# Kernel tuning notes

Hardware: AMD Instinct MI355X
Metric: run time of the kernel (lower is better)

The kernel has to match this reference:

```python
import jax, jax.numpy as jnp
from jax import lax

D_MODEL = 1024
BATCH = 2
SEQ = 16384
DEPTH = 2
DEC_BATCH = 8
DEC_SEQ = 4096

N_EVEN = (DEPTH + 1) // 2
N_ODD = DEPTH // 2
EPS = 1e-6

D_RNN = D_MODEL // 2
RG_HEADS = 8
RG_HEAD_DIM = D_RNN // RG_HEADS
RG_CONV = 4
RG_C = 8.0
MLA_HEADS = 8
Q_LORA = D_MODEL // 4
KV_LORA = D_MODEL // 8
QK_NOPE = 64
QK_ROPE = 32
V_DIM = 64
QK_DIM = QK_NOPE + QK_ROPE
ROPE_THETA = 10000.0
Q_BLOCK = 128
AB_IN = 2 * D_RNN + Q_LORA + KV_LORA + QK_ROPE
AB_OUT = D_RNN + MLA_HEADS * V_DIM
D_CONV = D_MODEL
C_CONV = 3
PEER_HEADS = 8
N_KEYS = 128
N_EXPERTS = N_KEYS * N_KEYS
PEER_TOPK = 16
D_KEY = 256
PEER_CHUNK = 128


def rms_norm(x, g):
    xf = x.astype(jnp.float32)
    y = xf * lax.rsqrt(jnp.mean(xf * xf, axis=-1, keepdims=True) + EPS)
    return (y * g.astype(jnp.float32)).astype(x.dtype)


def depthwise_conv(x, w, pad):
    return lax.conv_general_dilated(x, w[:, None, :].astype(x.dtype), window_strides=(1,), padding=[pad],
                                    dimension_numbers=('NWC', 'WIO', 'NWC'), feature_group_count=x.shape[-1])


def _lin_combine(e1, e2):
    a1, b1 = e1
    a2, b2 = e2
    return a1 * a2, a2 * b1 + b2


def rg_lru_scan(xc, wa, ba, wx, bx, lam):
    b_, s_, _ = xc.shape
    xh = xc.reshape(b_, s_, RG_HEADS, RG_HEAD_DIM)
    r = jax.nn.sigmoid(jnp.einsum('bshi,hij->bshj', xh, wa.astype(jnp.float32)).reshape(b_, s_, D_RNN) + ba.astype(jnp.float32))
    i = jax.nn.sigmoid(jnp.einsum('bshi,hij->bshj', xh, wx.astype(jnp.float32)).reshape(b_, s_, D_RNN) + bx.astype(jnp.float32))
    log_a = -RG_C * r * jax.nn.softplus(-lam.astype(jnp.float32))
    a = jnp.exp(log_a)
    b = jnp.sqrt(-jnp.expm1(2.0 * log_a)) * (i * xc)
    _, h = lax.associative_scan(_lin_combine, (a, b), axis=1)
    return h


def rope_tables(s_):
    inv = 1.0 / (ROPE_THETA ** (jnp.arange(0, QK_ROPE, 2, dtype=jnp.float32) / QK_ROPE))
    ang = jnp.arange(s_, dtype=jnp.float32)[:, None] * inv[None, :]
    return jnp.cos(ang), jnp.sin(ang)


def apply_rope(t, cos, sin):
    half = QK_ROPE // 2
    nope = t[..., :QK_NOPE]
    rot = t[..., QK_NOPE:].astype(jnp.float32)
    r1, r2 = rot[..., :half], rot[..., half:]
    c = cos[None, :, None, :]
    s = sin[None, :, None, :]
    rot = jnp.concatenate([r1 * c - r2 * s, r2 * c + r1 * s], axis=-1)
    return jnp.concatenate([nope, rot.astype(t.dtype)], axis=-1)


def block_attention(q, k, v):
    b_, s_, h_, dq = q.shape
    nb = s_ // Q_BLOCK
    qb = q.reshape(b_, nb, Q_BLOCK, h_, dq).transpose(1, 0, 2, 3, 4)
    scale = QK_DIM ** -0.5

    def one(qblk):
        s = jnp.einsum('bqhd,bkhd->bhqk', qblk, k).astype(jnp.float32) * scale
        p = jax.nn.softmax(s, axis=-1).astype(v.dtype)
        return jnp.einsum('bhqk,bkhd->bqhd', p, v)

    o = lax.map(one, qb)
    return o.transpose(1, 0, 2, 3, 4).reshape(b_, s_, h_ * V_DIM)


def mixer_ab(h, w_in, conv_w, conv_b, rg_wa, rg_ba, rg_wx, rg_bx, rg_lam,
             q_norm, w_uq, kv_norm, w_ukv, qn_q, qn_k, w_out):
    b_, s_, _ = h.shape
    z = h @ w_in
    cuts = [D_RNN, 2 * D_RNN, 2 * D_RNN + Q_LORA, 2 * D_RNN + Q_LORA + KV_LORA]
    xr, yr, q_lat, kv_lat, k_rope = jnp.split(z, cuts, axis=-1)
    xr = depthwise_conv(xr, conv_w, (2, 1)) + conv_b
    xf = xr.astype(jnp.float32)
    h_fw = rg_lru_scan(xf, rg_wa[0], rg_ba[0], rg_wx[0], rg_bx[0], rg_lam[0])
    h_bw = jnp.flip(rg_lru_scan(jnp.flip(xf, axis=1), rg_wa[1], rg_ba[1], rg_wx[1], rg_bx[1], rg_lam[1]), axis=1)
    rg_out = (h_fw + h_bw).astype(h.dtype) * jax.nn.gelu(yr)
    q = (rms_norm(q_lat, q_norm) @ w_uq).reshape(b_, s_, MLA_HEADS, QK_DIM)
    kv = (rms_norm(kv_lat, kv_norm) @ w_ukv).reshape(b_, s_, MLA_HEADS, QK_NOPE + V_DIM)
    k_nope, v = kv[..., :QK_NOPE], kv[..., QK_NOPE:]
    k = jnp.concatenate([k_nope, jnp.broadcast_to(k_rope[:, :, None, :], (b_, s_, MLA_HEADS, QK_ROPE))], axis=-1)
    q = rms_norm(q, qn_q)
    k = rms_norm(k, qn_k)
    cos, sin = rope_tables(s_)
    q = apply_rope(q, cos, sin)
    k = apply_rope(k, cos, sin)
    attn = block_attention(q, k, v)
    return jnp.concatenate([rg_out, attn], axis=-1) @ w_out


def mixer_c(h, w_in, conv_w, w_out):
    z = h @ w_in
    bg, cg, xin = jnp.split(z, 3, axis=-1)
    y = bg * depthwise_conv(cg * xin, conv_w, (1, 1))
    return y @ w_out


def peer(h, wq, k1, k2, u, v):
    b_, s_, d = h.shape
    t = b_ * s_
    hf = h.reshape(t, d)
    q = (hf @ wq).reshape(t, PEER_HEADS, D_KEY).astype(jnp.float32)
    half = D_KEY // 2
    s1 = jnp.einsum('thd,nd->thn', q[..., :half], k1.astype(jnp.float32))
    s2 = jnp.einsum('thd,nd->thn', q[..., half:], k2.astype(jnp.float32))
    v1, i1 = lax.top_k(s1, PEER_TOPK)
    v2, i2 = lax.top_k(s2, PEER_TOPK)
    cand = (v1[..., :, None] + v2[..., None, :]).reshape(t, PEER_HEADS, PEER_TOPK * PEER_TOPK)
    vs, j = lax.top_k(cand, PEER_TOPK)
    e1 = jnp.take_along_axis(i1, j // PEER_TOPK, axis=-1)
    e2 = jnp.take_along_axis(i2, j % PEER_TOPK, axis=-1)
    idx = e1 * N_KEYS + e2
    g = jax.nn.softmax(vs, axis=-1).astype(h.dtype)
    nc = t // PEER_CHUNK

    def chunk(args):
        xc, ic, gc = args
        act = jax.nn.gelu(jnp.einsum('chkd,cd->chk', u[ic], xc)) * gc
        return jnp.einsum('chk,chkd->cd', act, v[ic])

    out = lax.map(chunk, (hf.reshape(nc, PEER_CHUNK, d),
                          idx.reshape(nc, PEER_CHUNK, PEER_HEADS, PEER_TOPK),
                          g.reshape(nc, PEER_CHUNK, PEER_HEADS, PEER_TOPK)))
    return out.reshape(b_, s_, d)


def trunk(x, c, p):
    for i in range(DEPTH):
        mod = jax.nn.silu(c) @ p['ada_w'][i] + p['ada_b'][i]
        sh1, sc1, g1, sh2, sc2, g2 = jnp.split(mod[:, None, :], 6, axis=-1)
        h = rms_norm(x, p['norm1_g'][i]) * (1.0 + sc1) + sh1
        if i % 2 == 0:
            j = i // 2
            m = mixer_ab(h, p['ab_w_in'][j], p['rg_conv_w'][j], p['rg_conv_b'][j], p['rg_wa'][j], p['rg_ba'][j],
                         p['rg_wx'][j], p['rg_bx'][j], p['rg_lambda'][j], p['mla_q_norm'][j], p['mla_w_uq'][j],
                         p['mla_kv_norm'][j], p['mla_w_ukv'][j], p['mla_qn_q'][j], p['mla_qn_k'][j], p['ab_w_out'][j])
        else:
            j = i // 2
            m = mixer_c(h, p['c_w_in'][j], p['c_conv_w'][j], p['c_w_out'][j])
        x = x + g1 * m
        h = rms_norm(x, p['norm2_g'][i]) * (1.0 + sc2) + sh2
        x = x + g2 * peer(h, p['peer_wq'][i], p['peer_k1'][i], p['peer_k2'][i], p['peer_u'][i], p['peer_v'][i])
    return x


def setup_inputs(seed: int = 0) -> dict:
    key = jax.random.key(seed)
    keys = iter(jax.random.split(key, 64))
    f32 = jnp.float32

    def nrm(shape, scale):
        return jax.random.normal(next(keys), shape, f32) * scale

    def gain(shape):
        return 1.0 + nrm(shape, 0.05)

    u_lam = jax.random.uniform(next(keys), (N_EVEN, 2, D_RNN), f32, 0.9, 0.999)
    a0 = u_lam ** (1.0 / RG_C)
    rg_lambda = jnp.log(a0) - jnp.log1p(-a0)
    return {
        'x_prompt': nrm((BATCH, SEQ, D_MODEL), 1.0),
        'x_sample': nrm((DEC_BATCH, DEC_SEQ, D_MODEL), 1.0),
        'c_prompt': nrm((BATCH, D_MODEL), 1.0),
        'c_sample': nrm((DEC_BATCH, D_MODEL), 1.0),
        'ada_w': nrm((DEPTH, D_MODEL, 6 * D_MODEL), 0.02),
        'ada_b': nrm((DEPTH, 6 * D_MODEL), 0.01),
        'norm1_g': gain((DEPTH, D_MODEL)),
        'norm2_g': gain((DEPTH, D_MODEL)),
        'ab_w_in': nrm((N_EVEN, D_MODEL, AB_IN), D_MODEL ** -0.5),
        'rg_conv_w': nrm((N_EVEN, RG_CONV, D_RNN), RG_CONV ** -0.5),
        'rg_conv_b': nrm((N_EVEN, D_RNN), 0.01),
        'rg_wa': nrm((N_EVEN, 2, RG_HEADS, RG_HEAD_DIM, RG_HEAD_DIM), RG_HEAD_DIM ** -0.5),
        'rg_ba': nrm((N_EVEN, 2, D_RNN), 0.01),
        'rg_wx': nrm((N_EVEN, 2, RG_HEADS, RG_HEAD_DIM, RG_HEAD_DIM), RG_HEAD_DIM ** -0.5),
        'rg_bx': nrm((N_EVEN, 2, D_RNN), 0.01),
        'rg_lambda': rg_lambda,
        'mla_q_norm': gain((N_EVEN, Q_LORA)),
        'mla_w_uq': nrm((N_EVEN, Q_LORA, MLA_HEADS * QK_DIM), Q_LORA ** -0.5),
        'mla_kv_norm': gain((N_EVEN, KV_LORA)),
        'mla_w_ukv': nrm((N_EVEN, KV_LORA, MLA_HEADS * (QK_NOPE + V_DIM)), KV_LORA ** -0.5),
        'mla_qn_q': gain((N_EVEN, QK_DIM)),
        'mla_qn_k': gain((N_EVEN, QK_DIM)),
        'ab_w_out': nrm((N_EVEN, AB_OUT, D_MODEL), AB_OUT ** -0.5),
        'c_w_in': nrm((N_ODD, D_MODEL, 3 * D_CONV), D_MODEL ** -0.5),
        'c_conv_w': nrm((N_ODD, C_CONV, D_CONV), C_CONV ** -0.5),
        'c_w_out': nrm((N_ODD, D_CONV, D_MODEL), D_CONV ** -0.5),
        'peer_wq': nrm((DEPTH, D_MODEL, PEER_HEADS * D_KEY), D_MODEL ** -0.5),
        'peer_k1': nrm((DEPTH, N_KEYS, D_KEY // 2), (D_KEY // 2) ** -0.5),
        'peer_k2': nrm((DEPTH, N_KEYS, D_KEY // 2), (D_KEY // 2) ** -0.5),
        'peer_u': nrm((DEPTH, N_EXPERTS, D_MODEL), D_MODEL ** -0.5),
        'peer_v': nrm((DEPTH, N_EXPERTS, D_MODEL), PEER_HEADS ** -0.5),
    }


def reference(x_prompt, x_sample, c_prompt, c_sample, ada_w, ada_b, norm1_g, norm2_g, ab_w_in, rg_conv_w, rg_conv_b,
              rg_wa, rg_ba, rg_wx, rg_bx, rg_lambda, mla_q_norm, mla_w_uq, mla_kv_norm, mla_w_ukv, mla_qn_q, mla_qn_k,
              ab_w_out, c_w_in, c_conv_w, c_w_out, peer_wq, peer_k1, peer_k2, peer_u, peer_v):
    p = dict(ada_w=ada_w, ada_b=ada_b, norm1_g=norm1_g, norm2_g=norm2_g, ab_w_in=ab_w_in, rg_conv_w=rg_conv_w,
             rg_conv_b=rg_conv_b, rg_wa=rg_wa, rg_ba=rg_ba, rg_wx=rg_wx, rg_bx=rg_bx, rg_lambda=rg_lambda,
             mla_q_norm=mla_q_norm, mla_w_uq=mla_w_uq, mla_kv_norm=mla_kv_norm, mla_w_ukv=mla_w_ukv,
             mla_qn_q=mla_qn_q, mla_qn_k=mla_qn_k, ab_w_out=ab_w_out, c_w_in=c_w_in, c_conv_w=c_conv_w,
             c_w_out=c_w_out, peer_wq=peer_wq, peer_k1=peer_k1, peer_k2=peer_k2, peer_u=peer_u, peer_v=peer_v)
    y_prompt = trunk(x_prompt, c_prompt, p)
    y_sample = trunk(x_sample, c_sample, p)
    return (y_prompt, y_sample)
```

## Files before the change

kernel.hip:

```cpp
#include <hip/hip_runtime.h>
#include <hip/hip_cooperative_groups.h>
#include <cstdio>
#include <cstdint>
namespace cg = cooperative_groups;

typedef unsigned short bf16_t;
using bf16x8 = __attribute__((ext_vector_type(8))) short;
using bf16x4 = __attribute__((ext_vector_type(4))) short;
using f32x16 = __attribute__((ext_vector_type(16))) float;

#define T_TOK 65536
#define EPSN 1e-6f

struct Params {
  const float* in[31];
  float* out;
  unsigned char* ws;
};

constexpr size_t MBY = (size_t)1 << 20;
constexpr size_t OFF_WIN = 0;
constexpr size_t OFF_WUQ = OFF_WIN + (size_t)1536 * 1024 * 2;
constexpr size_t OFF_WUKV = OFF_WUQ + (size_t)768 * 256 * 2;
constexpr size_t OFF_WGATE = OFF_WUKV + (size_t)1024 * 128 * 2;
constexpr size_t OFF_WOUT = OFF_WGATE + (size_t)16 * 128 * 64 * 2;
constexpr size_t OFF_WCIN = OFF_WOUT + (size_t)1024 * 1024 * 2;
constexpr size_t OFF_WCOUT = OFF_WCIN + (size_t)3072 * 1024 * 2;
constexpr size_t OFF_WPQ = OFF_WCOUT + (size_t)1024 * 1024 * 2;
constexpr size_t OFF_KEYS = OFF_WPQ + (size_t)2 * 2048 * 1024 * 2;
constexpr size_t OFF_MOD = OFF_KEYS + (size_t)4 * 128 * 128 * 2;
constexpr size_t OFF_C8 = OFF_MOD + (size_t)2 * 10 * 6144 * 4;
constexpr size_t OFF_RSTDQ = OFF_C8 + 4096;
constexpr size_t OFF_RSTDKV = OFF_RSTDQ + (size_t)T_TOK * 4;
constexpr size_t OFF_AGGA = OFF_RSTDKV + (size_t)T_TOK * 4;
constexpr size_t OFF_AGGB = OFF_AGGA + 2 * MBY;
constexpr size_t OFF_CARRY = OFF_AGGB + 2 * MBY;
constexpr size_t OFF_CNT = OFF_CARRY + 2 * MBY;
static_assert(OFF_CNT + 4096 < 40 * MBY, "small region overflow");
constexpr size_t OFF_H = 40 * MBY;
constexpr size_t OFF_R1 = 168 * MBY;
constexpr size_t OFF_Z2 = OFF_R1 + 128 * MBY;
constexpr size_t OFF_XC = OFF_R1 + 180 * MBY;
constexpr size_t OFF_B = 424 * MBY;
constexpr size_t OFF_VT = OFF_B + 96 * MBY;
constexpr size_t OFF_UT = OFF_B;
constexpr size_t OFF_VTAB = OFF_B + 32 * MBY;
constexpr size_t OFF_IDX = OFF_B + 64 * MBY;
constexpr size_t OFF_GW = OFF_B + 96 * MBY;
constexpr size_t WS_NEED = 584 * MBY;

#define LDS_BYTES 73728

__device__ __forceinline__ float bf2f(unsigned short h) { return __uint_as_float(((unsigned)h) << 16); }
__device__ __forceinline__ unsigned short f2bf(float f) {
  unsigned u = __float_as_uint(f);
  u += 0x7fffu + ((u >> 16) & 1u);
  return (unsigned short)(u >> 16);
}
typedef __bf16 hwbf16x2 __attribute__((ext_vector_type(2)));
typedef float f32x2 __attribute__((ext_vector_type(2)));
__device__ __forceinline__ unsigned pack2(float a, float b) {
  f32x2 v = {a, b};
  hwbf16x2 r = __builtin_convertvector(v, hwbf16x2);
  return *(unsigned*)&r;
}
__device__ __forceinline__ float lo2f(unsigned u) { return __uint_as_float(u << 16); }
__device__ __forceinline__ float hi2f(unsigned u) { return __uint_as_float(u & 0xffff0000u); }
__device__ __forceinline__ float gelu_t(float x) {
  float u = 0.7978845608f * (x + 0.044715f * x * x * x);
  float t = 1.f - 2.f / (1.f + __expf(2.f * u));
  return 0.5f * x * (1.f + t);
}
__device__ __forceinline__ float sigmoid_f(float x) { return 1.f / (1.f + __expf(-x)); }
__device__ __forceinline__ float wave_sum(float v) {
#pragma unroll
  for (int o = 32; o > 0; o >>= 1) v += __shfl_xor(v, o);
  return v;
}
struct SeqInfo { int b, s0, S; };
__device__ __forceinline__ SeqInfo seq_of(int t) {
  SeqInfo r;
  if (t < 32768) { r.b = t >> 14; r.s0 = r.b << 14; r.S = 16384; }
  else { int u = (t - 32768) >> 12; r.b = 2 + u; r.s0 = 32768 + (u << 12); r.S = 4096; }
  return r;
}
__device__ __forceinline__ const float* xin_row(const Params& p, int t) {
  return t < 32768 ? p.in[0] + (size_t)t * 1024 : p.in[1] + (size_t)(t - 32768) * 1024;
}

__device__ __forceinline__ void gemm_tile(const bf16_t* __restrict__ A, int lda, const bf16_t* __restrict__ B, int ldb,
                                          int K, f32x16 (&acc)[2][2], bf16_t* sm) {
  const int tid = threadIdx.x, lane = tid & 63, wave = tid >> 6, wm = wave >> 1, wn = wave & 1;
  const int lr = tid >> 3, lc = (tid & 7) * 8;
  uint4 ra[4], rb[4];
  const bf16_t* Ap = A + (size_t)lr * lda + lc;
  const bf16_t* Bp = B + (size_t)lr * ldb + lc;
#pragma unroll
  for (int i = 0; i < 4; i++) {
    ra[i] = *(const uint4*)(Ap + (size_t)(i * 32) * lda);
    rb[i] = *(const uint4*)(Bp + (size_t)(i * 32) * ldb);
  }
#pragma unroll
  for (int mi = 0; mi < 2; mi++)
#pragma unroll
    for (int ni = 0; ni < 2; ni++)
#pragma unroll
      for (int r = 0; r < 16; r++) acc[mi][ni][r] = 0.f;
  {
    bf16_t* sA = sm; bf16_t* sB = sm + 128 * 72;
#pragma unroll
    for (int i = 0; i < 4; i++) {
      *(uint4*)(sA + (lr + i * 32) * 72 + lc) = ra[i];
      *(uint4*)(sB + (lr + i * 32) * 72 + lc) = rb[i];
    }
  }
  __syncthreads();
  const int nk = K >> 6;
  for (int kt = 0; kt < nk; ++kt) {
    const bf16_t* cA = sm + (kt & 1) * (2 * 128 * 72);
    const bf16_t* cB = cA + 128 * 72;
    if (kt + 1 < nk) {
#pragma unroll
      for (int i = 0; i < 4; i++) {
        ra[i] = *(const uint4*)(Ap + (size_t)(i * 32) * lda + (kt + 1) * 64);
        rb[i] = *(const uint4*)(Bp + (size_t)(i * 32) * ldb + (kt + 1) * 64);
      }
    }
#pragma unroll
    for (int kk = 0; kk < 4; ++kk) {
      bf16x8 a[2], b[2];
#pragma unroll
      for (int mi = 0; mi < 2; mi++)
        a[mi] = *(const bf16x8*)(cA + (wm * 64 + mi * 32 + (lane & 31)) * 72 + kk * 16 + (lane >> 5) * 8);
#pragma unroll
      for (int ni = 0; ni < 2; ni++)
        b[ni] = *(const bf16x8*)(cB + (wn * 64 + ni * 32 + (lane & 31)) * 72 + kk * 16 + (lane >> 5) * 8);
#pragma unroll
      for (int mi = 0; mi < 2; mi++)
#pragma unroll
        for (int ni = 0; ni < 2; ni++)
          acc[mi][ni] = __builtin_amdgcn_mfma_f32_32x32x16_bf16(a[mi], b[ni], acc[mi][ni], 0, 0, 0);
    }
    if (kt + 1 < nk) {
      bf16_t* nA = sm + ((kt + 1) & 1) * (2 * 128 * 72);
      bf16_t* nB = nA + 128 * 72;
#pragma unroll
      for (int i = 0; i < 4; i++) {
        *(uint4*)(nA + (lr + i * 32) * 72 + lc) = ra[i];
        *(uint4*)(nB + (lr + i * 32) * 72 + lc) = rb[i];
      }
    }
    __syncthreads();
  }
}

#define EPI_ROW(wm, mi, r, lane) ((wm) * 64 + (mi) * 32 + 8 * ((r) >> 2) + 4 * ((lane) >> 5) + ((r) & 3))
#define EPI_COL(wn, ni, lane) ((wn) * 64 + (ni) * 32 + ((lane) & 31))

template <class F>
__device__ __forceinline__ void tconv(bf16_t* dst, int N, int K, F src, float* tile) {
  const int tn = N >> 6, tk = K >> 6;
  for (int it = blockIdx.x; it < tn * tk; it += gridDim.x) {
    const int n0 = (it % tn) << 6, k0 = (it / tn) << 6;
    for (int i = threadIdx.x; i < 4096; i += 256) { int kk = i >> 6, nn = i & 63; tile[kk * 65 + nn] = src(k0 + kk, n0 + nn); }
    __syncthreads();
    for (int i = threadIdx.x; i < 4096; i += 256) { int nn = i >> 6, kk = i & 63; dst[(size_t)(n0 + nn) * K + k0 + kk] = f2bf(tile[kk * 65 + nn]); }
    __syncthreads();
  }
}

__device__ __forceinline__ void phase_prep(const Params& p, unsigned char* smem) {
  unsigned char* ws = p.ws;
  float* tile = (float*)smem;
  const int tid = threadIdx.x;
  const int gtid = blockIdx.x * 256 + tid, gsz = gridDim.x * 256;
  {
    const float* w_in = p.in[8];
    tconv((bf16_t*)(ws + OFF_WIN), 1536, 1024, [=](int k, int n) { return n < 1440 ? w_in[(size_t)k * 1440 + n] : 0.f; }, tile);
    const float* w_uq = p.in[17]; const float* qn = p.in[16];
    tconv((bf16_t*)(ws + OFF_WUQ), 768, 256, [=](int k, int n) { return w_uq[k * 768 + n] * qn[k]; }, tile);
    const float* w_ukv = p.in[19]; const float* kvn = p.in[18];
    tconv((bf16_t*)(ws + OFF_WUKV), 1024, 128, [=](int k, int n) { return w_ukv[k * 1024 + n] * kvn[k]; }, tile);
    const float* wa = p.in[11]; const float* wx = p.in[13];
    for (int hd = 0; hd < 16; ++hd) {
      const int h = hd >> 1, d = hd & 1;
      tconv((bf16_t*)(ws + OFF_WGATE) + hd * 128 * 64, 128, 64, [=](int k, int n) {
        int wn = n >> 6, ty = (n >> 5) & 1, j = n & 31; int c = wn * 32 + j;
        const float* W = ty ? wx : wa;
        return W[((d * 8 + h) * 64 + k) * 64 + c]; }, tile);
    }
    const float* w_out = p.in[22];
    tconv((bf16_t*)(ws + OFF_WOUT), 1024, 1024, [=](int k, int n) { return w_out[((k + 512) & 1023) * 1024 + n]; }, tile);
    const float* c_w_in = p.in[23];
    tconv((bf16_t*)(ws + OFF_WCIN), 3072, 1024, [=](int k, int n) {
      int col;
      if (n < 1024) col = n;
      else { int q = n - 1024; int tl = q >> 7, wi = q & 127; int wn = wi >> 6, ty = (wi >> 5) & 1, j = wi & 31; col = 1024 + ty * 1024 + tl * 64 + wn * 32 + j; }
      return c_w_in[(size_t)k * 3072 + col]; }, tile);
    const float* c_w_out = p.in[25];
    tconv((bf16_t*)(ws + OFF_WCOUT), 1024, 1024, [=](int k, int n) { return c_w_out[k * 1024 + n]; }, tile);
    const float* wq = p.in[26];
    for (int l = 0; l < 2; ++l)
      tconv((bf16_t*)(ws + OFF_WPQ) + (size_t)l * 2048 * 1024, 2048, 1024, [=](int k, int n) { return wq[((size_t)(l * 1024 + k)) * 2048 + n]; }, tile);
  }
  {
    bf16_t* keys = (bf16_t*)(ws + OFF_KEYS);
    const float* k1 = p.in[27]; const float* k2 = p.in[28];
    for (int i = gtid; i < 65536; i += gsz) {
      int l = i >> 15, pp = (i >> 14) & 1, r = i & 16383;
      keys[i] = f2bf((pp ? k2 : k1)[l * 16384 + r]);
    }
    float* c8 = (float*)(ws + OFF_C8);
    const float* lam = p.in[15];
    for (int i = gtid; i < 1024; i += gsz) c8[i] = 8.f * log1pf(__expf(-lam[i])) * 1.44269504f;
    if (gtid < 16) ((int*)(ws + OFF_CNT))[gtid] = 0;
  }
  {
    float* silu_s = (float*)smem;
    float* red = silu_s + 10240;
    float* mod = (float*)(ws + OFF_MOD);
    const float* cp = p.in[2]; const float* cs = p.in[3];
    const float* ada_w = p.in[4]; const float* ada_b = p.in[5];
    __syncthreads();
    for (int i = tid; i < 10240; i += 256) {
      int b = i >> 10, k = i & 1023;
      float c = b < 2 ? cp[b * 1024 + k] : cs[(b - 2) * 1024 + k];
// ... 70 lines not shown
      float4 sc = *(const float4*)(md + 1024 + idx);
      float y0 = v[j].x * rstd * gg.x * (1.f + sc.x) + sh.x;
      float y1 = v[j].y * rstd * gg.y * (1.f + sc.y) + sh.y;
      float y2 = v[j].z * rstd * gg.z * (1.f + sc.z) + sh.z;
      float y3 = v[j].w * rstd * gg.w * (1.f + sc.w) + sh.w;
      *(uint2*)(H + (size_t)t * 1024 + idx) = make_uint2(pack2(y0, y1), pack2(y2, y3));
    }
  }
}

__device__ __forceinline__ void phase_g1(const Params& p, bf16_t* sm) {
  const int lane = threadIdx.x & 63, wave = threadIdx.x >> 6, wm = wave >> 1, wn = wave & 1;
  const bf16_t* H = (const bf16_t*)(p.ws + OFF_H);
  const bf16_t* W = (const bf16_t*)(p.ws + OFF_WIN);
  bf16_t* Z1 = (bf16_t*)(p.ws + OFF_R1);
  bf16_t* Z2 = (bf16_t*)(p.ws + OFF_Z2);
  for (int it = blockIdx.x; it < 512 * 12; it += gridDim.x) {
    const int mt = it / 12, nt = it % 12;
    f32x16 acc[2][2];
    gemm_tile(H + (size_t)mt * 128 * 1024, 1024, W + (size_t)nt * 128 * 1024, 1024, 1024, acc, sm);
#pragma unroll
    for (int mi = 0; mi < 2; mi++)
#pragma unroll
      for (int ni = 0; ni < 2; ni++) {
        const int col = nt * 128 + EPI_COL(wn, ni, lane);
#pragma unroll
        for (int r = 0; r < 16; r++) {
          const int row = mt * 128 + EPI_ROW(wm, mi, r, lane);
          const unsigned short v = f2bf(acc[mi][ni][r]);
          if (col < 1024) Z1[(size_t)row * 1024 + col] = v;
          else if (col < 1440) Z2[(size_t)row * 416 + (col - 1024)] = v;
        }
      }
  }
}

__device__ __forceinline__ void phase_conv0(const Params& p) {
  const int gtid = blockIdx.x * 256 + threadIdx.x, gsz = gridDim.x * 256;
  const bf16_t* Z1 = (const bf16_t*)(p.ws + OFF_R1);
  const bf16_t* Z2 = (const bf16_t*)(p.ws + OFF_Z2);
  bf16_t* XC = (bf16_t*)(p.ws + OFF_XC);
  const float* cw = p.in[9]; const float* cb = p.in[10];
  for (int i = gtid; i < T_TOK * 64; i += gsz) {
    const int t = i >> 6, c = (i & 63) * 8;
    SeqInfo si = seq_of(t);
    float acc[8];
#pragma unroll
    for (int j = 0; j < 8; j++) acc[j] = cb[c + j];
#pragma unroll
    for (int k = 0; k < 4; k++) {
      const int tt = t + k - 2;
      if (tt >= si.s0 && tt < si.s0 + si.S) {
        uint4 v = *(const uint4*)(Z1 + (size_t)tt * 1024 + c);
        const float* w = cw + k * 512 + c;
        acc[0] += w[0] * lo2f(v.x); acc[1] += w[1] * hi2f(v.x);
        acc[2] += w[2] * lo2f(v.y); acc[3] += w[3] * hi2f(v.y);
        acc[4] += w[4] * lo2f(v.z); acc[5] += w[5] * hi2f(v.z);
        acc[6] += w[6] * lo2f(v.w); acc[7] += w[7] * hi2f(v.w);
      }
    }
    *(uint4*)(XC + (size_t)t * 512 + c) = make_uint4(pack2(acc[0], acc[1]), pack2(acc[2], acc[3]), pack2(acc[4], acc[5]), pack2(acc[6], acc[7]));
  }
  const int lane = threadIdx.x & 63;
  const int gw = gtid >> 6, nw = gsz >> 6;
  float* rq = (float*)(p.ws + OFF_RSTDQ);
  float* rkv = (float*)(p.ws + OFF_RSTDKV);
  for (int t = gw; t < T_TOK; t += nw) {
    const bf16_t* z = Z2 + (size_t)t * 416;
    uint2 a = *(const uint2*)(z + lane * 4);
    unsigned b = *(const unsigned*)(z + 256 + lane * 2);
    float ssq = lo2f(a.x) * lo2f(a.x) + hi2f(a.x) * hi2f(a.x) + lo2f(a.y) * lo2f(a.y) + hi2f(a.y) * hi2f(a.y);
    float ssk = lo2f(b) * lo2f(b) + hi2f(b) * hi2f(b);
    ssq = wave_sum(ssq); ssk = wave_sum(ssk);
    if (lane == 0) { rq[t] = rsqrtf(ssq * (1.f / 256.f) + EPSN); rkv[t] = rsqrtf(ssk * (1.f / 128.f) + EPSN); }
  }
}

__device__ __forceinline__ void phase_g234(const Params& p, bf16_t* sm) {
  const int lane = threadIdx.x & 63, wave = threadIdx.x >> 6, wm = wave >> 1, wn = wave & 1;
  const bf16_t* Z2 = (const bf16_t*)(p.ws + OFF_Z2);
  const bf16_t* XC = (const bf16_t*)(p.ws + OFF_XC);
  bf16_t* QR = (bf16_t*)(p.ws + OFF_H);
  bf16_t* Kb = (bf16_t*)(p.ws + OFF_B);
  bf16_t* Vt = (bf16_t*)(p.ws + OFF_VT);
  unsigned* AB = (unsigned*)p.out;
  const float* rq = (const float*)(p.ws + OFF_RSTDQ);
  const float* rkv = (const float*)(p.ws + OFF_RSTDKV);
  const float* c8 = (const float*)(p.ws + OFF_C8);
  for (int it = blockIdx.x; it < 15360; it += gridDim.x) {
    f32x16 acc[2][2];
    if (it < 3072) {
      const int mt = it / 6, nt = it % 6;
      gemm_tile(Z2 + (size_t)mt * 128 * 416, 416, (const bf16_t*)(p.ws + OFF_WUQ) + nt * 128 * 256, 256, 256, acc, sm);
#pragma unroll
      for (int mi = 0; mi < 2; mi++)
#pragma unroll
        for (int r = 0; r < 16; r++) {
          const int row = mt * 128 + EPI_ROW(wm, mi, r, lane);
          const float rs = rq[row];
#pragma unroll
          for (int ni = 0; ni < 2; ni++) {
            const int col = nt * 128 + EPI_COL(wn, ni, lane);
            QR[(size_t)row * 768 + col] = f2bf(acc[mi][ni][r] * rs);
          }
        }
    } else if (it < 7168) {
      const int j = it - 3072;
      const int mt = j >> 3, h = j & 7;
      gemm_tile(Z2 + (size_t)mt * 128 * 416 + 256, 416, (const bf16_t*)(p.ws + OFF_WUKV) + h * 128 * 128, 128, 128, acc, sm);
      SeqInfo si = seq_of(mt * 128);
      if (wn == 0) {
#pragma unroll
        for (int mi = 0; mi < 2; mi++)
#pragma unroll
          for (int r = 0; r < 16; r++) {
            const int row = mt * 128 + EPI_ROW(wm, mi, r, lane);
            const float rs = rkv[row];
            const size_t krow = (size_t)si.s0 * 8 + (size_t)h * si.S + (row - si.s0);
#pragma unroll
            for (int ni = 0; ni < 2; ni++)
              Kb[krow * 96 + ni * 32 + (lane & 31)] = f2bf(acc[mi][ni][r] * rs);
          }
      } else {
        bf16_t* vb = Vt + ((size_t)si.s0 * 8 + (size_t)h * si.S) * 64;
#pragma unroll
        for (int mi = 0; mi < 2; mi++)
#pragma unroll
          for (int rg = 0; rg < 4; rg++) {
            const int t4 = mt * 128 + wm * 64 + mi * 32 + 8 * rg + 4 * (lane >> 5);
            const float r0 = rkv[t4], r1 = rkv[t4 + 1], r2 = rkv[t4 + 2], r3 = rkv[t4 + 3];
#pragma unroll
            for (int ni = 0; ni < 2; ni++) {
              const int dv = ni * 32 + (lane & 31);
              uint2 pk = make_uint2(pack2(acc[mi][ni][rg * 4 + 0] * r0, acc[mi][ni][rg * 4 + 1] * r1),
                                    pack2(acc[mi][ni][rg * 4 + 2] * r2, acc[mi][ni][rg * 4 + 3] * r3));
              *(uint2*)(vb + (size_t)dv * si.S + (t4 - si.s0)) = pk;
            }
          }
      }
    } else {
      const int j = it - 7168;
      const int mt = j >> 4, hd = j & 15, h = hd >> 1, d = hd & 1;
      gemm_tile(XC + (size_t)mt * 128 * 512 + h * 64, 512, (const bf16_t*)(p.ws + OFF_WGATE) + hd * 128 * 64, 64, 64, acc, sm);
      const int c = h * 64 + wn * 32 + (lane & 31);
      const float ba = p.in[12][d * 512 + c], bx = p.in[14][d * 512 + c], cc8 = c8[d * 512 + c];
#pragma unroll
      for (int mi = 0; mi < 2; mi++)
#pragma unroll
        for (int r = 0; r < 16; r++) {
          const int row = mt * 128 + EPI_ROW(wm, mi, r, lane);
          const float rg = sigmoid_f(acc[mi][0][r] + ba);
          const float ig = sigmoid_f(acc[mi][1][r] + bx);
          const float l2a = -rg * cc8;
          const float a2 = exp2f(2.f * l2a);
          const float xv = bf2f(XC[(size_t)row * 512 + c]);
          const float bb = sqrtf(fmaxf(1.f - a2, 0.f)) * ig * xv;
          AB[((size_t)d * T_TOK + row) * 512 + c] = pack2(l2a, bb);
        }
    }
  }
}

__device__ __forceinline__ void unpack8(uint4 v, float* f) {
  f[0] = lo2f(v.x); f[1] = hi2f(v.x); f[2] = lo2f(v.y); f[3] = hi2f(v.y);
  f[4] = lo2f(v.z); f[5] = hi2f(v.z); f[6] = lo2f(v.w); f[7] = hi2f(v.w);
}
__device__ __forceinline__ uint4 pack8(const float* f) {
  return make_uint4(pack2(f[0], f[1]), pack2(f[2], f[3]), pack2(f[4], f[5]), pack2(f[6], f[7]));
}
__device__ __forceinline__ float sumsq8(uint4 v) {
  float a0 = lo2f(v.x), a1 = hi2f(v.x), a2 = lo2f(v.y), a3 = hi2f(v.y), a4 = lo2f(v.z), a5 = hi2f(v.z), a6 = lo2f(v.w), a7 = hi2f(v.w);
  return a0 * a0 + a1 * a1 + a2 * a2 + a3 * a3 + a4 * a4 + a5 * a5 + a6 * a6 + a7 * a7;
}
__device__ __forceinline__ void norm_rope96(uint4 (&v)[12], const float* __restrict__ gain, float outscale, const float (&cs)[16], const float (&sn)[16]) {
  float ss = 0.f;
#pragma unroll
  for (int i = 0; i < 12; i++) ss += sumsq8(v[i]);
  const float rstd = rsqrtf(ss * (1.f / 96.f) + EPSN);
#pragma unroll
  for (int i = 0; i < 8; i++) {
    float f[8]; unpack8(v[i], f);
#pragma unroll
    for (int j = 0; j < 8; j++) f[j] = f[j] * rstd * gain[i * 8 + j] * outscale;
    v[i] = pack8(f);
  }
#pragma unroll
  for (int q = 0; q < 2; q++) {
    float f1[8], f2[8]; unpack8(v[8 + q], f1); unpack8(v[10 + q], f2);
#pragma unroll
    for (int j = 0; j < 8; j++) {
      const float r1 = f1[j] * rstd * gain[64 + q * 8 + j];
      const float r2 = f2[j] * rstd * gain[80 + q * 8 + j];
      const float c = cs[q * 8 + j], s = sn[q * 8 + j];
      f1[j] = (r1 * c - r2 * s) * outscale;
      f2[j] = (r2 * c + r1 * s) * outscale;
    }
    v[8 + q] = pack8(f1); v[10 + q] = pack8(f2);
  }
}

#define QSCALE (0.10206207261596575f * 1.4426950408889634f)

__device__ __forceinline__ void phase_qkprep_scan1(const Params& p) {
  const int tid = threadIdx.x;
  bf16_t* QR = (bf16_t*)(p.ws + OFF_H);
  bf16_t* Kb = (bf16_t*)(p.ws + OFF_B);
  const bf16_t* Z2 = (const bf16_t*)(p.ws + OFF_Z2);
  const unsigned* AB = (const unsigned*)p.out;
  float* aggA = (float*)(p.ws + OFF_AGGA);
  float* aggB = (float*)(p.ws + OFF_AGGB);
  for (int it = blockIdx.x; it < 4096; it += gridDim.x) {
    if (it < 2048) {
      const int i = it * 256 + tid;
      const int t = i >> 3, h = i & 7;
      SeqInfo si = seq_of(t);
      const float pos = (float)(t - si.s0);
      float cs[16], sn[16];
#pragma unroll
      for (int k = 0; k < 16; k++) {
        const float inv = exp2f(-(float)k * (13.287712379549449f / 16.f));
        float rev = pos * inv * 0.15915494309189535f;
        rev = rev - floorf(rev);
        cs[k] = __builtin_amdgcn_cosf(rev);
        sn[k] = __builtin_amdgcn_sinf(rev);
      }
      uint4 v[12];
      bf16_t* qp = QR + (size_t)t * 768 + h * 96;
#pragma unroll
      for (int k = 0; k < 12; k++) v[k] = *(const uint4*)(qp + k * 8);
      norm_rope96(v, p.in[20], QSCALE, cs, sn);
#pragma unroll
      for (int k = 0; k < 12; k++) *(uint4*)(qp + k * 8) = v[k];
      bf16_t* kp = Kb + ((size_t)si.s0 * 8 + (size_t)h * si.S + (t - si.s0)) * 96;
#pragma unroll
      for (int k = 0; k < 8; k++) v[k] = *(const uint4*)(kp + k * 8);
#pragma unroll
      for (int k = 0; k < 4; k++) v[8 + k] = *(const uint4*)(Z2 + (size_t)t * 416 + 384 + k * 8);
      norm_rope96(v, p.in[21], 1.f, cs, sn);
#pragma unroll
      for (int k = 0; k < 12; k++) *(uint4*)(kp + k * 8) = v[k];
    } else {
      const int i = (it - 2048) * 256 + tid;
      const int c = i & 511, ch = (i >> 9) & 511, d = i >> 18;
      const unsigned* ab = AB + ((size_t)d * T_TOK + (size_t)ch * 128) * 512 + c;
      float A = 1.f, Bv = 0.f;
      if (d == 0) {
        for (int s = 0; s < 128; s++) { unsigned u = ab[(size_t)s * 512]; float a = exp2f(lo2f(u)); Bv = a * Bv + hi2f(u); A *= a; }
      } else {
        for (int s = 127; s >= 0; s--) { unsigned u = ab[(size_t)s * 512]; float a = exp2f(lo2f(u)); Bv = a * Bv + hi2f(u); A *= a; }
      }
      aggA[i] = A; aggB[i] = Bv;
    }
  }
}

__device__ __forceinline__ void phase_scan2(const Params& p) {
  const int gtid = blockIdx.x * 256 + threadIdx.x, gsz = gridDim.x * 256;
  const float* aggA = (const float*)(p.ws + OFF_AGGA);
  const float* aggB = (const float*)(p.ws + OFF_AGGB);
  float* carry = (float*)(p.ws + OFF_CARRY);
  for (int i = gtid; i < 10240; i += gsz) {
    const int d = i / 5120, rem = i % 5120, seq = rem >> 9, c = rem & 511;
    const int ch0 = seq < 2 ? seq * 128 : 256 + (seq - 2) * 32;
    const int nch = seq < 2 ? 128 : 32;
    float cr = 0.f;
    if (d == 0) {
      for (int j = 0; j < nch; j++) { const int o = ((d * 512) + ch0 + j) * 512 + c; carry[o] = cr; cr = aggA[o] * cr + aggB[o]; }
    } else {
      for (int j = nch - 1; j >= 0; j--) { const int o = ((d * 512) + ch0 + j) * 512 + c; carry[o] = cr; cr = aggA[o] * cr + aggB[o]; }
    }
  }
}

__device__ __forceinline__ void scan3_item(const Params& p, int it) {
  const int i = it * 256 + threadIdx.x;
  const int c = i & 511, ch = i >> 9;
  unsigned* AB = (unsigned*)p.out;
  const float* carry = (const float*)(p.ws + OFF_CARRY);
  bf16_t* Z1 = (bf16_t*)(p.ws + OFF_R1);
  unsigned* abf = AB + ((size_t)ch * 128) * 512 + c;
  unsigned* abb = AB + ((size_t)T_TOK + (size_t)ch * 128) * 512 + c;
  float hst = carry[ch * 512 + c];
  for (int s = 0; s < 128; s++) {
    unsigned u = abf[(size_t)s * 512];
    hst = exp2f(lo2f(u)) * hst + hi2f(u);
    abf[(size_t)s * 512] = __float_as_uint(hst);
  }
  hst = carry[(512 + ch) * 512 + c];
  bf16_t* zp = Z1 + ((size_t)ch * 128) * 1024 + 512 + c;
  for (int s = 127; s >= 0; s--) {
    unsigned u = abb[(size_t)s * 512];
    hst = exp2f(lo2f(u)) * hst + hi2f(u);
    const float tot = hst + __uint_as_float(abf[(size_t)s * 512]);
    const float yr = bf2f(zp[(size_t)s * 1024]);
    zp[(size_t)s * 1024] = f2bf(tot * gelu_t(yr));
  }
}

#define KS_STRIDE 104
#define VS_STRIDE 72
#define ATT_BUF (64 * KS_STRIDE + 64 * VS_STRIDE)
__device__ __forceinline__ void attn_item(const Params& p, int seq, int h, int qt, bf16_t* sm) {
  const int tid = threadIdx.x, lane = tid & 63, w = tid >> 6, hh = lane >> 5, l31 = lane & 31;
  int s0, S;
  if (seq < 2) { s0 = seq << 14; S = 16384; } else { s0 = 32768 + ((seq - 2) << 12); S = 4096; }
  const bf16_t* Q = (const bf16_t*)(p.ws + OFF_H) + ((size_t)(s0 + qt * 128)) * 768 + h * 96;
  const bf16_t* Kp = (const bf16_t*)(p.ws + OFF_B) + ((size_t)s0 * 8 + (size_t)h * S) * 96;
  const bf16_t* Vp = (const bf16_t*)(p.ws + OFF_VT) + ((size_t)s0 * 8 + (size_t)h * S) * 64;
  bf16_t* Z1 = (bf16_t*)(p.ws + OFF_R1);
  bf16x8 qf[6];
#pragma unroll
  for (int kk = 0; kk < 6; kk++) qf[kk] = *(const bf16x8*)(Q + (size_t)(w * 32 + l31) * 768 + kk * 16 + hh * 8);
  f32x16 o[2];
#pragma unroll
  for (int r = 0; r < 16; r++) { o[0][r] = 0.f; o[1][r] = 0.f; }
  float m = -1e30f, l = 0.f;
  const int kr0 = tid / 12, kc0 = (tid % 12) * 8;
  const int kr1 = (tid + 256) / 12, kc1 = ((tid + 256) % 12) * 8;
  const int kr2 = (tid + 512) / 12, kc2 = ((tid + 512) % 12) * 8;
  const int vr0 = tid >> 3, vc0 = (tid & 7) * 8;
  const int vr1 = (tid + 256) >> 3, vc1 = vc0;
  const int ko0 = kr0 * KS_STRIDE + kc0, ko1 = kr1 * KS_STRIDE + kc1, ko2 = kr2 * KS_STRIDE + kc2;
  const int vo0 = 64 * KS_STRIDE + vr0 * VS_STRIDE + vc0, vo1 = 64 * KS_STRIDE + vr1 * VS_STRIDE + vc1;
  const bf16_t* kg0 = Kp + (size_t)kr0 * 96 + kc0;
  const bf16_t* kg1 = Kp + (size_t)kr1 * 96 + kc1;
  const bf16_t* kg2 = Kp + (size_t)kr2 * 96 + kc2;
  const bf16_t* vg0 = Vp + (size_t)vr0 * S + vc0;
  const bf16_t* vg1 = Vp + (size_t)vr1 * S + vc1;
  uint4 rk0 = *(const uint4*)kg0, rk1 = *(const uint4*)kg1, rk2 = *(const uint4*)kg2;
  uint4 rv0 = *(const uint4*)vg0, rv1 = *(const uint4*)vg1;
  __syncthreads();
  *(uint4*)(sm + ko0) = rk0; *(uint4*)(sm + ko1) = rk1; *(uint4*)(sm + ko2) = rk2;
  *(uint4*)(sm + vo0) = rv0; *(uint4*)(sm + vo1) = rv1;
  __syncthreads();
  const int nt = S >> 6;
  for (int kt = 0; kt < nt; ++kt) {
    const bf16_t* Ks = sm + (kt & 1) * ATT_BUF;
    const bf16_t* Vs = Ks + 64 * KS_STRIDE;
    if (kt + 1 < nt) {
      const size_t k0 = (size_t)(kt + 1) * 64;
      rk0 = *(const uint4*)(kg0 + k0 * 96); rk1 = *(const uint4*)(kg1 + k0 * 96); rk2 = *(const uint4*)(kg2 + k0 * 96);
      rv0 = *(const uint4*)(vg0 + k0); rv1 = *(const uint4*)(vg1 + k0);
    }
    f32x16 s[2];
#pragma unroll
    for (int sub = 0; sub < 2; sub++) {
#pragma unroll
      for (int r = 0; r < 16; r++) s[sub][r] = 0.f;
#pragma unroll
      for (int kk = 0; kk < 6; kk++) {
        bf16x8 kf = *(const bf16x8*)(Ks + (sub * 32 + l31) * KS_STRIDE + kk * 16 + hh * 8);
        s[sub] = __builtin_amdgcn_mfma_f32_32x32x16_bf16(kf, qf[kk], s[sub], 0, 0, 0);
      }
    }
    float mx = s[0][0];
#pragma unroll
    for (int r = 0; r < 16; r++) { mx = fmaxf(mx, s[0][r]); mx = fmaxf(mx, s[1][r]); }
    mx = fmaxf(mx, __shfl_xor(mx, 32));
    const float mn = fmaxf(m, mx);
    const float alpha = exp2f(m - mn);
    m = mn;
    float ps = 0.f;
#pragma unroll
    for (int sub = 0; sub < 2; sub++)
#pragma unroll
      for (int r = 0; r < 16; r++) { float pv = exp2f(s[sub][r] - mn); ps += pv; s[sub][r] = pv; }
    l = l * alpha + ps;
#pragma unroll
    for (int r = 0; r < 16; r++) { o[0][r] *= alpha; o[1][r] *= alpha; }
#pragma unroll
    for (int sub = 0; sub < 2; sub++)
#pragma unroll
      for (int st = 0; st < 2; st++) {
        union { bf16x8 v; unsigned u[4]; } pf;
#pragma unroll
        for (int j = 0; j < 4; j++) pf.u[j] = pack2(s[sub][8 * st + 2 * j], s[sub][8 * st + 2 * j + 1]);
#pragma unroll
        for (int dvt = 0; dvt < 2; dvt++) {
          const bf16_t* vp = Vs + (dvt * 32 + l31) * VS_STRIDE + sub * 32 + 16 * st + 4 * hh;
          union { bf16x8 v; uint2 u[2]; } vf;
          vf.u[0] = *(const uint2*)(vp);
          vf.u[1] = *(const uint2*)(vp + 8);
          o[dvt] = __builtin_amdgcn_mfma_f32_32x32x16_bf16(vf.v, pf.v, o[dvt], 0, 0, 0);
        }
      }
    if (kt + 1 < nt) {
      bf16_t* nK = sm + ((kt + 1) & 1) * ATT_BUF;
      *(uint4*)(nK + ko0) = rk0; *(uint4*)(nK + ko1) = rk1; *(uint4*)(nK + ko2) = rk2;
      *(uint4*)(nK + vo0) = rv0; *(uint4*)(nK + vo1) = rv1;
    }
    __syncthreads();
  }
  const float lt = l + __shfl_xor(l, 32);
  const float inv = 1.f / lt;
  const size_t trow = (size_t)(s0 + qt * 128 + w * 32 + l31);
#pragma unroll
  for (int dvt = 0; dvt < 2; dvt++)
#pragma unroll
    for (int rg = 0; rg < 4; rg++) {
      const int dv = dvt * 32 + 8 * rg + 4 * hh;
      uint2 pk = make_uint2(pack2(o[dvt][rg * 4 + 0] * inv, o[dvt][rg * 4 + 1] * inv), pack2(o[dvt][rg * 4 + 2] * inv, o[dvt][rg * 4 + 3] * inv));
      *(uint2*)(Z1 + trow * 1024 + h * 64 + dv) = pk;
    }
}

__device__ __forceinline__ void phase_attn_scan3(const Params& p, bf16_t* sm) {
  __shared__ int s_item;
  int* cnt = (int*)(p.ws + OFF_CNT);
  const int tid = threadIdx.x;
  for (int dq = 0; dq < 8; ++dq) {
    const int q = (blockIdx.x + dq) & 7;
    while (true) {
      __syncthreads();
      if (tid == 0) s_item = atomicAdd(&cnt[q], 1);
      __syncthreads();
      const int it = s_item;
      if (it >= 512) break;
      int seq, h, qt;
      if (it < 256) { const int pair = q + 8 * (it >> 7); seq = pair >> 3; h = pair & 7; qt = it & 127; }
      else { const int j = it - 256; const int pair = q + 8 * (j >> 5); seq = 2 + (pair >> 3); h = pair & 7; qt = j & 31; }
      attn_item(p, seq, h, qt, sm);
    }
  }
  while (true) {
    __syncthreads();
    if (tid == 0) s_item = atomicAdd(&cnt[8], 1);
    __syncthreads();
    const int it = s_item;
    if (it >= 1024) break;
    scan3_item(p, it);
  }
}

__device__ __forceinline__ void phase_gres(const Params& p, const bf16_t* A, const bf16_t* W, int layer, bool res_from_input, bf16_t* sm) {
  const int lane = threadIdx.x & 63, wave = threadIdx.x >> 6, wm = wave >> 1, wn = wave & 1;
  const float* mod = (const float*)(p.ws + OFF_MOD);
  for (int it = blockIdx.x; it < 512 * 8; it += gridDim.x) {
    const int mt = it >> 3, nt = it & 7;
    f32x16 acc[2][2];
    gemm_tile(A + (size_t)mt * 128 * 1024, 1024, W + (size_t)nt * 128 * 1024, 1024, 1024, acc, sm);
    SeqInfo si = seq_of(mt * 128);
    const float* g1 = mod + (layer * 10 + si.b) * 6144 + 2 * 1024;
#pragma unroll
    for (int ni = 0; ni < 2; ni++) {
      const int col = nt * 128 + EPI_COL(wn, ni, lane);
      const float gg = g1[col];
#pragma unroll
      for (int mi = 0; mi < 2; mi++)
#pragma unroll
        for (int r = 0; r < 16; r++) {
          const int row = mt * 128 + EPI_ROW(wm, mi, r, lane);
          const float xr = res_from_input ? xin_row(p, row)[col] : p.out[(size_t)row * 1024 + col];
          p.out[(size_t)row * 1024 + col] = xr + gg * acc[mi][ni][r];
        }
    }
  }
}

__device__ __forceinline__ void phase_pq(const Params& p, int layer, bf16_t* sm) {
  const int lane = threadIdx.x & 63, wave = threadIdx.x >> 6, wm = wave >> 1, wn = wave & 1;
  const bf16_t* H = (const bf16_t*)(p.ws + OFF_H);
  const bf16_t* W = (const bf16_t*)(p.ws + OFF_WPQ) + (size_t)layer * 2048 * 1024;
  bf16_t* PQ = (bf16_t*)(p.ws + OFF_R1);
  for (int it = blockIdx.x; it < 512 * 16; it += gridDim.x) {
    const int mt = it >> 4, nt = it & 15;
    f32x16 acc[2][2];
    gemm_tile(H + (size_t)mt * 128 * 1024, 1024, W + (size_t)nt * 128 * 1024, 1024, 1024, acc, sm);
#pragma unroll
    for (int mi = 0; mi < 2; mi++)
#pragma unroll
      for (int ni = 0; ni < 2; ni++) {
        const int col = nt * 128 + EPI_COL(wn, ni, lane);
#pragma unroll
        for (int r = 0; r < 16; r++) {
          const int row = mt * 128 + EPI_ROW(wm, mi, r, lane);
          PQ[(size_t)row * 2048 + col] = f2bf(acc[mi][ni][r]);
        }
      }
  }
}

#define TK_INSERT(v, ix, xv, xi)                                  \
  {                                                               \
    float cx_ = (xv); int ci_ = (xi);                             \
    _Pragma("unroll") for (int k_ = 0; k_ < 16; k_++) {           \
      const bool gt_ = cx_ > v[k_];                               \
      const float tv_ = gt_ ? v[k_] : cx_;                        \
      const int ti_ = gt_ ? ix[k_] : ci_;                         \
      v[k_] = gt_ ? cx_ : v[k_];                                  \
      ix[k_] = gt_ ? ci_ : ix[k_];                                \
      cx_ = tv_; ci_ = ti_;                                       \
    }                                                             \
  }

__device__ __forceinline__ void phase_topk(const Params& p, int layer, bf16_t* sm) {
  const int tid = threadIdx.x, lane = tid & 63, wave = tid >> 6, wm = wave >> 1, wn = wave & 1;
  const bf16_t* PQ = (const bf16_t*)(p.ws + OFF_R1);
  const bf16_t* KEYS = (const bf16_t*)(p.ws + OFF_KEYS) + (size_t)layer * 2 * 16384;
  int* IDX = (int*)(p.ws + OFF_IDX);
  float* GW = (float*)(p.ws + OFF_GW);
  float* sc = (float*)sm;
  for (int it = blockIdx.x; it < 512 * 8; it += gridDim.x) {
    const int mt = it >> 3, h = it & 7;
    float v1[16], v2[16]; int i1[16], i2[16];
#pragma unroll
    for (int k = 0; k < 16; k++) { v1[k] = -3.0e38f; v2[k] = -3.0e38f; i1[k] = 0; i2[k] = 0; }
#pragma unroll
    for (int pp = 0; pp < 2; pp++) {
      f32x16 acc[2][2];
      gemm_tile(PQ + (size_t)mt * 128 * 2048 + h * 256 + pp * 128, 2048, KEYS + pp * 16384, 128, 128, acc, sm);
#pragma unroll
      for (int mi = 0; mi < 2; mi++)
#pragma unroll
        for (int ni = 0; ni < 2; ni++)
#pragma unroll
          for (int r = 0; r < 16; r++)
            sc[EPI_ROW(wm, mi, r, lane) * 129 + EPI_COL(wn, ni, lane)] = acc[mi][ni][r];
      __syncthreads();
      if (tid < 128) {
        const float* rowp = sc + tid * 129;
        if (pp == 0) { for (int j = 0; j < 128; j++) { const float x = rowp[j]; TK_INSERT(v1, i1, x, j); } }
        else { for (int j = 0; j < 128; j++) { const float x = rowp[j]; TK_INSERT(v2, i2, x, j); } }
// ... 284 lines not shown
```

Before: 14.09 ms.

## Use hardware exp2/rcp intrinsics, batch scan loads, skip unchanged softmax rescale

```diff
diff --git a/kernel.hip b/kernel.hip
--- a/kernel.hip
+++ b/kernel.hip
@@ -66,12 +66,14 @@
 }
 __device__ __forceinline__ float lo2f(unsigned u) { return __uint_as_float(u << 16); }
 __device__ __forceinline__ float hi2f(unsigned u) { return __uint_as_float(u & 0xffff0000u); }
+__device__ __forceinline__ float fexp2(float x) { return __builtin_amdgcn_exp2f(x); }
+__device__ __forceinline__ float frcp(float x) { return __builtin_amdgcn_rcpf(x); }
 __device__ __forceinline__ float gelu_t(float x) {
   float u = 0.7978845608f * (x + 0.044715f * x * x * x);
-  float t = 1.f - 2.f / (1.f + __expf(2.f * u));
+  float t = 1.f - 2.f * frcp(1.f + fexp2(u * 2.8853900817779268f));
   return 0.5f * x * (1.f + t);
 }
-__device__ __forceinline__ float sigmoid_f(float x) { return 1.f / (1.f + __expf(-x)); }
+__device__ __forceinline__ float sigmoid_f(float x) { return frcp(1.f + fexp2(-1.4426950408889634f * x)); }
 __device__ __forceinline__ float wave_sum(float v) {
 #pragma unroll
   for (int o = 32; o > 0; o >>= 1) v += __shfl_xor(v, o);
@@ -448,9 +450,9 @@
           const float rg = sigmoid_f(acc[mi][0][r] + ba);
           const float ig = sigmoid_f(acc[mi][1][r] + bx);
           const float l2a = -rg * cc8;
-          const float a2 = exp2f(2.f * l2a);
+          const float a2 = fexp2(2.f * l2a);
           const float xv = bf2f(XC[(size_t)row * 512 + c]);
-          const float bb = sqrtf(fmaxf(1.f - a2, 0.f)) * ig * xv;
+          const float bb = __builtin_amdgcn_sqrtf(fmaxf(1.f - a2, 0.f)) * ig * xv;
           AB[((size_t)d * T_TOK + row) * 512 + c] = pack2(l2a, bb);
         }
     }
@@ -541,9 +543,21 @@
       const unsigned* ab = AB + ((size_t)d * T_TOK + (size_t)ch * 128) * 512 + c;
       float A = 1.f, Bv = 0.f;
       if (d == 0) {
-        for (int s = 0; s < 128; s++) { unsigned u = ab[(size_t)s * 512]; float a = exp2f(lo2f(u)); Bv = a * Bv + hi2f(u); A *= a; }
+        for (int sb = 0; sb < 128; sb += 16) {
+          unsigned u[16];
+#pragma unroll
+          for (int j = 0; j < 16; j++) u[j] = ab[(size_t)(sb + j) * 512];
+#pragma unroll
+          for (int j = 0; j < 16; j++) { float a = fexp2(lo2f(u[j])); Bv = a * Bv + hi2f(u[j]); A *= a; }
+        }
       } else {
-        for (int s = 127; s >= 0; s--) { unsigned u = ab[(size_t)s * 512]; float a = exp2f(lo2f(u)); Bv = a * Bv + hi2f(u); A *= a; }
+        for (int sb = 112; sb >= 0; sb -= 16) {
+          unsigned u[16];
+#pragma unroll
+          for (int j = 0; j < 16; j++) u[j] = ab[(size_t)(sb + j) * 512];
+#pragma unroll
+          for (int j = 15; j >= 0; j--) { float a = fexp2(lo2f(u[j])); Bv = a * Bv + hi2f(u[j]); A *= a; }
+        }
       }
       aggA[i] = A; aggB[i] = Bv;
     }
@@ -560,10 +574,23 @@
     const int ch0 = seq < 2 ? seq * 128 : 256 + (seq - 2) * 32;
     const int nch = seq < 2 ? 128 : 32;
     float cr = 0.f;
+    const int ob = ((d * 512) + ch0) * 512 + c;
     if (d == 0) {
-      for (int j = 0; j < nch; j++) { const int o = ((d * 512) + ch0 + j) * 512 + c; carry[o] = cr; cr = aggA[o] * cr + aggB[o]; }
+      for (int jb = 0; jb < nch; jb += 16) {
+        float av[16], bv[16];
+#pragma unroll
+        for (int j = 0; j < 16; j++) { av[j] = aggA[ob + (jb + j) * 512]; bv[j] = aggB[ob + (jb + j) * 512]; }
+#pragma unroll
+        for (int j = 0; j < 16; j++) { carry[ob + (jb + j) * 512] = cr; cr = av[j] * cr + bv[j]; }
+      }
     } else {
-      for (int j = nch - 1; j >= 0; j--) { const int o = ((d * 512) + ch0 + j) * 512 + c; carry[o] = cr; cr = aggA[o] * cr + aggB[o]; }
+      for (int jb = nch - 16; jb >= 0; jb -= 16) {
+        float av[16], bv[16];
+#pragma unroll
+        for (int j = 0; j < 16; j++) { av[j] = aggA[ob + (jb + j) * 512]; bv[j] = aggB[ob + (jb + j) * 512]; }
+#pragma unroll
+        for (int j = 15; j >= 0; j--) { carry[ob + (jb + j) * 512] = cr; cr = av[j] * cr + bv[j]; }
+      }
     }
   }
 }
@@ -577,19 +604,29 @@
   unsigned* abf = AB + ((size_t)ch * 128) * 512 + c;
   unsigned* abb = AB + ((size_t)T_TOK + (size_t)ch * 128) * 512 + c;
   float hst = carry[ch * 512 + c];
-  for (int s = 0; s < 128; s++) {
-    unsigned u = abf[(size_t)s * 512];
-    hst = exp2f(lo2f(u)) * hst + hi2f(u);
-    abf[(size_t)s * 512] = __float_as_uint(hst);
+  for (int sb = 0; sb < 128; sb += 16) {
+    unsigned u[16];
+#pragma unroll
+    for (int j = 0; j < 16; j++) u[j] = abf[(size_t)(sb + j) * 512];
+#pragma unroll
+    for (int j = 0; j < 16; j++) { hst = fexp2(lo2f(u[j])) * hst + hi2f(u[j]); u[j] = __float_as_uint(hst); }
+#pragma unroll
+    for (int j = 0; j < 16; j++) abf[(size_t)(sb + j) * 512] = u[j];
   }
   hst = carry[(512 + ch) * 512 + c];
   bf16_t* zp = Z1 + ((size_t)ch * 128) * 1024 + 512 + c;
-  for (int s = 127; s >= 0; s--) {
-    unsigned u = abb[(size_t)s * 512];
-    hst = exp2f(lo2f(u)) * hst + hi2f(u);
-    const float tot = hst + __uint_as_float(abf[(size_t)s * 512]);
-    const float yr = bf2f(zp[(size_t)s * 1024]);
-    zp[(size_t)s * 1024] = f2bf(tot * gelu_t(yr));
+  for (int sb = 112; sb >= 0; sb -= 16) {
+    unsigned u[16]; float fw[16]; unsigned short yv[16];
+#pragma unroll
+    for (int j = 0; j < 16; j++) { u[j] = abb[(size_t)(sb + j) * 512]; fw[j] = __uint_as_float(abf[(size_t)(sb + j) * 512]); yv[j] = zp[(size_t)(sb + j) * 1024]; }
+#pragma unroll
+    for (int j = 15; j >= 0; j--) {
+      hst = fexp2(lo2f(u[j])) * hst + hi2f(u[j]);
+      const float tot = hst + fw[j];
+      yv[j] = f2bf(tot * gelu_t(bf2f(yv[j])));
+    }
+#pragma unroll
+    for (int j = 0; j < 16; j++) zp[(size_t)(sb + j) * 1024] = yv[j];
   }
 }
 
@@ -654,16 +691,19 @@
     for (int r = 0; r < 16; r++) { mx = fmaxf(mx, s[0][r]); mx = fmaxf(mx, s[1][r]); }
     mx = fmaxf(mx, __shfl_xor(mx, 32));
     const float mn = fmaxf(m, mx);
-    const float alpha = exp2f(m - mn);
+    const float alpha = fexp2(m - mn);
+    const bool changed = mn > m;
     m = mn;
     float ps = 0.f;
 #pragma unroll
     for (int sub = 0; sub < 2; sub++)
 #pragma unroll
-      for (int r = 0; r < 16; r++) { float pv = exp2f(s[sub][r] - mn); ps += pv; s[sub][r] = pv; }
+      for (int r = 0; r < 16; r++) { float pv = fexp2(s[sub][r] - mn); ps += pv; s[sub][r] = pv; }
     l = l * alpha + ps;
-#pragma unroll
-    for (int r = 0; r < 16; r++) { o[0][r] *= alpha; o[1][r] *= alpha; }
+    if (__any(changed)) {
+#pragma unroll
+      for (int r = 0; r < 16; r++) { o[0][r] *= alpha; o[1][r] *= alpha; }
+    }
 #pragma unroll
     for (int sub = 0; sub < 2; sub++)
 #pragma unroll
```

Result: faster. 13.44 ms (-4.6%).
